# Kernel optimization log

Measured on AMD Instinct MI355X. Metric: run time of the kernel, lower is better.

## Reference

```python
import math
import jax
import jax.numpy as jnp
from jax import lax

D_MODEL = 1024
BATCH = 4
SEQ = 8192
DEPTH = 2

CTX_LEN = 256
GRID_W = 64
D_MIX = D_MODEL
D_FF = 4 * D_MODEL
N_MOD = 6
EPS = 1e-6

HY_WIDTH = D_MIX // 4
HY_ORDER = 2
HY_SHORT = 3
HY_EMB = 33
HY_BANDS = (HY_EMB - 1) // 2
HY_FFN = 64
HY_TARGET = 1e-2
HY_FAST_PCT = 0.3
HY_SLOW_PCT = 1.5
HY_COLS = (HY_ORDER + 1) * HY_WIDTH
HY_FILT_OUT = 2 * HY_ORDER * HY_WIDTH

RET_DK = 64
RET_DV = 64
RET_HEADS = (D_MIX // 4) // RET_DV
RET_CHUNK = 128
RET_COLS = RET_HEADS * (2 * RET_DK + 2 * RET_DV)

MLA_V = 64
MLA_HEADS = (D_MIX // 2) // MLA_V
MLA_NOPE = 64
MLA_ROPE = 32
MLA_QK = MLA_NOPE + MLA_ROPE
MLA_Q_LORA = D_MODEL // 4
MLA_KV_LORA = D_MODEL // 8
MLA_COLS = MLA_Q_LORA + MLA_KV_LORA + MLA_ROPE
ROPE_BASE = 10000.0
ATTN_BLOCK = 128

IN_COLS = HY_COLS + RET_COLS + MLA_COLS


def rms_norm(x, gain):
    xf = x.astype(jnp.float32)
    y = xf * lax.rsqrt(jnp.mean(xf * xf, axis=-1, keepdims=True) + EPS)
    return (y * gain.astype(jnp.float32)).astype(x.dtype)


def modulate(x, gain, shift, scale):
    return rms_norm(x, gain) * (1 + scale) + shift


def ada_terms(cond, w, b):
    m = jax.nn.silu(cond) @ w + b
    return jnp.split(m[..., None, :], N_MOD, axis=-1)


def squared_relu_mlp(h, w1, w2):
    return jnp.square(jax.nn.relu(h @ w1)) @ w2


def short_conv(u, w, b):
    L = u.shape[1]
    pad = HY_SHORT // 2
    up = jnp.pad(u, ((0, 0), (pad, pad), (0, 0)))
    out = b
    for j in range(HY_SHORT):
        out = out + up[:, j:j + L] * w[j]
    return out


def hyena_filter_spectrum(L, w1, b1, sin_freq, w2, b2, w3):
    f32 = jnp.float32
    t = jnp.linspace(0.0, 1.0, L, dtype=f32)[:, None]
    bands = jnp.linspace(1e-4, HY_BANDS - 1, HY_BANDS, dtype=f32)[None, :]
    ang = (2.0 * math.pi / L) * jnp.arange(L, dtype=f32)[:, None] * bands
    z = jnp.concatenate([t, jnp.cos(ang), -jnp.sin(ang)], axis=-1)
    h = jnp.sin(sin_freq[0] * (z @ w1 + b1))
    h = jnp.sin(sin_freq[1] * (h @ w2 + b2))
    h = (h @ w3).reshape(L, 2, HY_ORDER, HY_WIDTH)
    max_decay = math.log(HY_TARGET) / HY_FAST_PCT
    min_decay = math.log(HY_TARGET) / HY_SLOW_PCT
    deltas = jnp.abs(jnp.linspace(min_decay, max_decay, HY_WIDTH, dtype=f32))
    h = h * jnp.exp(-t[:, :, None, None] * deltas)
    fwd, bwd = h[:, 0], h[:, 1]
    kern = jnp.concatenate([(fwd[0] + bwd[0])[None], fwd[1:], jnp.zeros_like(fwd[:1]), bwd[1:][::-1]], axis=0)
    kern = kern / jnp.sum(jnp.abs(kern), axis=0, keepdims=True)
    return jnp.fft.rfft(kern, axis=0)


def long_conv(z, kf, bias):
    L = z.shape[1]
    zf = z.astype(jnp.float32)
    y = jnp.fft.irfft(jnp.fft.rfft(zf, n=2 * L, axis=1) * kf, n=2 * L, axis=1)[:, :L]
    return (y + zf * bias).astype(z.dtype)


def hyena_mixer(u, conv_w, conv_b, w1, b1, sin_freq, w2, b2, w3, bias):
    f32 = jnp.float32
    L = u.shape[1]
    u = short_conv(u, conv_w, conv_b)
    x1, x2, v = jnp.split(u, 3, axis=-1)
    kf = hyena_filter_spectrum(L, w1.astype(f32), b1.astype(f32), sin_freq.astype(f32),
                               w2.astype(f32), b2.astype(f32), w3.astype(f32))
    bias = bias.astype(f32)
    z = x1 * long_conv(v, kf[:, 0], bias[0])
    return x2 * long_conv(z, kf[:, 1], bias[1])


def retention_heads(cols):
    B, L, _ = cols.shape
    hk, hv = RET_HEADS * RET_DK, RET_HEADS * RET_DV
    q, k, v, g = jnp.split(cols, [hk, 2 * hk, 2 * hk + hv], axis=-1)
    to_heads = lambda a, d: a.reshape(B, L, RET_HEADS, d).transpose(0, 2, 1, 3)
    return to_heads(q, RET_DK), to_heads(k, RET_DK) * RET_DK ** -0.5, to_heads(v, RET_DV), g


def retention_final_state(k, v, log_gamma):
    L = k.shape[2]
    w = jnp.exp(log_gamma[:, None] * (L - 1 - jnp.arange(L, dtype=jnp.float32)))
    return jnp.einsum('bhld,bhle,hl->bhde', k.astype(jnp.float32), v.astype(jnp.float32), w)


def retention_chunkwise(q, k, v, log_gamma, s0):
    f32 = jnp.float32
    B, H, L, dk = q.shape
    dv = v.shape[-1]
    C = RET_CHUNK
    N = L // C
    qc = q.astype(f32).reshape(B, H, N, C, dk)
    kc = k.astype(f32).reshape(B, H, N, C, dk)
    vc = v.astype(f32).reshape(B, H, N, C, dv)
    pos = jnp.arange(C, dtype=f32)
    lg = log_gamma[:, None]
    diff = pos[:, None] - pos[None, :]
    decay = jnp.where(diff >= 0, jnp.exp(lg[:, :, None] * jnp.maximum(diff, 0.0)), 0.0)
    scores = jnp.einsum('bhncd,bhnmd->bhncm', qc, kc) * decay[:, None]
    inner = jnp.einsum('bhncm,bhnme->bhnce', scores, vc)
    zeta = jnp.exp(lg * (C - 1 - pos))
    xi = jnp.exp(lg * (pos + 1))
    chunk_kv = jnp.einsum('bhnmd,bhnme,hm->nbhde', kc, vc, zeta)
    g_chunk = jnp.exp(log_gamma * C)[:, None, None]

    def step(s, kv):
        return g_chunk * s + kv, s

    _, s_prev = lax.scan(step, s0.astype(f32), chunk_kv)
    cross = jnp.einsum('bhncd,nbhde,hc->bhnce', qc, s_prev, xi)
    return (inner + cross).reshape(B, H, L, dv)


def retention_bidir(q, k, v, lg_f, lg_b, s_f, s_b):
    flip = lambda a: jnp.flip(a, axis=2)
    out_f = retention_chunkwise(q, k, v, lg_f, s_f)
    out_b = flip(retention_chunkwise(flip(q), flip(k), flip(v), lg_b, s_b))
    return out_f + out_b


def retention_output(o, g):
    B, H, L, dv = o.shape
    o = o * lax.rsqrt(jnp.mean(o * o, axis=-1, keepdims=True) + EPS)
    o = o.transpose(0, 2, 1, 3).reshape(B, L, H * dv).astype(g.dtype)
    return jax.nn.silu(g) * o


def axial_rope_tables(L, dtype):
    f32 = jnp.float32
    rows = L // GRID_W
    row = jnp.repeat(jnp.arange(rows), GRID_W).astype(f32)
    col = jnp.tile(jnp.arange(GRID_W), rows).astype(f32)
    n_freq = MLA_ROPE // 4
    inv = ROPE_BASE ** (-jnp.arange(n_freq, dtype=f32) / n_freq)
    ang_r = row[:, None] * inv
    ang_c = col[:, None] * inv
    return tuple(a[:, None, :].astype(dtype) for a in
                 (jnp.cos(ang_r), jnp.sin(ang_r), jnp.cos(ang_c), jnp.sin(ang_c)))


def rotate(x, cos, sin):
    x1, x2 = jnp.split(x, 2, axis=-1)
    return jnp.concatenate([x1 * cos - x2 * sin, x1 * sin + x2 * cos], axis=-1)


def apply_axial_rope(x, cos_r, sin_r, cos_c, sin_c):
    xr, xc = jnp.split(x, 2, axis=-1)
    return jnp.concatenate([rotate(xr, cos_r, sin_r), rotate(xc, cos_c, sin_c)], axis=-1)


def mla_split(cols):
    return jnp.split(cols, [MLA_Q_LORA, MLA_Q_LORA + MLA_KV_LORA], axis=-1)


def mla_queries(c_q, q_norm_g, w_uq, rope):
    B, L, _ = c_q.shape
    q = (rms_norm(c_q, q_norm_g) @ w_uq).reshape(B, L, MLA_HEADS, MLA_QK)
    q_nope, q_rope = q[..., :MLA_NOPE], q[..., MLA_NOPE:]
    if rope is not None:
        q_rope = apply_axial_rope(q_rope, *rope)
    return jnp.concatenate([q_nope, q_rope], axis=-1) * MLA_QK ** -0.5


def mla_keys_values(c_kv, k_rope, kv_norm_g, w_ukv, rope):
    B, L, _ = c_kv.shape
    kv = (rms_norm(c_kv, kv_norm_g) @ w_ukv).reshape(B, L, MLA_HEADS, MLA_NOPE + MLA_V)
    k_nope, v = kv[..., :MLA_NOPE], kv[..., MLA_NOPE:]
    k_rope = k_rope[:, :, None, :]
    if rope is not None:
        k_rope = apply_axial_rope(k_rope, *rope)
    k = jnp.concatenate([k_nope, jnp.broadcast_to(k_rope, (B, L, MLA_HEADS, MLA_ROPE))], axis=-1)
    return k, v


def block_softmax_attention(q, k, v):
    B, Lq, H, dq = q.shape
    nb = Lq // ATTN_BLOCK
    qb = jnp.moveaxis(q.reshape(B, nb, ATTN_BLOCK, H, dq), 1, 0)

    def one_block(qi):
        s = jnp.einsum('bqhd,bkhd->bhqk', qi, k, preferred_element_type=jnp.float32)
        p = jax.nn.softmax(s, axis=-1).astype(v.dtype)
        return jnp.einsum('bhqk,bkhd->bqhd', p, v)

    o = lax.map(one_block, qb)
    return jnp.moveaxis(o, 0, 1).reshape(B, Lq, H * v.shape[-1])


def trunk_layer(x, xc, c, c_ctx, rope, p, last):
    f32 = jnp.float32
    sh1, sc1, ga1, sh2, sc2, ga2 = ada_terms(c, p['w_ada'], p['b_ada'])
    csh1, csc1, cga1, csh2, csc2, cga2 = ada_terms(c_ctx, p['w_ada'], p['b_ada'])

    u = modulate(x, p['norm1_g'], sh1, sc1) @ p['w_in']
    uc = modulate(xc, p['norm1_g'], csh1, csc1) @ p['w_in']
    u_hy, u_ret, u_mla = jnp.split(u, [HY_COLS, HY_COLS + RET_COLS], axis=-1)
    uc_hy, uc_ret, uc_mla = jnp.split(uc, [HY_COLS, HY_COLS + RET_COLS], axis=-1)
    hy_params = (p['hy_conv_w'], p['hy_conv_b'], p['hy_ffn_w1'], p['hy_ffn_b1'], p['hy_sin_freq'],
                 p['hy_ffn_w2'], p['hy_ffn_b2'], p['hy_ffn_w3'], p['hy_bias'])

    hy = hyena_mixer(u_hy, *hy_params)

    lg = jnp.log1p(-jnp.exp(p['ret_log_decay'].astype(f32)))
    q, k, v, g = retention_heads(u_ret)
    cq, ck, cv, cg = retention_heads(uc_ret)
    s_f = retention_final_state(ck, cv, lg[0])
    s_b = retention_final_state(jnp.flip(ck, axis=2), jnp.flip(cv, axis=2), lg[1])
    ret = retention_output(retention_bidir(q, k, v, lg[0], lg[1], s_f, s_b), g)

    lcq, lckv, lkr = mla_split(u_mla)
    ccq, cckv, ckr = mla_split(uc_mla)
    k_ctx, v_ctx = mla_keys_values(cckv, ckr, p['mla_kv_norm_g'], p['mla_w_ukv'], None)
    k_lat, v_lat = mla_keys_values(lckv, lkr, p['mla_kv_norm_g'], p['mla_w_ukv'], rope)
    q_lat = mla_queries(lcq, p['mla_q_norm_g'], p['mla_w_uq'], rope)
    att = block_softmax_attention(q_lat, jnp.concatenate([k_lat, k_ctx], axis=1),
                                  jnp.concatenate([v_lat, v_ctx], axis=1))

    x = x + ga1 * (jnp.concatenate([hy, ret, att], axis=-1) @ p['w_out'])
    x = x + ga2 * squared_relu_mlp(modulate(x, p['norm2_g'], sh2, sc2), p['mlp_w1'], p['mlp_w2'])

    if not last:
        hy_c = hyena_mixer(uc_hy, *hy_params)
        zero = jnp.zeros_like(s_f)
# ... rest of the reference not shown
```

## Files before the change

### kernel.hip

```cpp
#include <hip/hip_runtime.h>
#include <hip/hip_cooperative_groups.h>
namespace cg = cooperative_groups;

#ifndef MULTI_LAUNCH
#define MULTI_LAUNCH 0
#endif

#define DI __device__ __forceinline__
#define NI __device__ __noinline__
typedef unsigned short u16;
typedef short bf16x8 __attribute__((ext_vector_type(8)));
typedef float f32x16 __attribute__((ext_vector_type(16)));
typedef __bf16 bf2_t __attribute__((ext_vector_type(2)));
typedef unsigned u32x4 __attribute__((ext_vector_type(4)));
#define MFMA32(a, b, c) __builtin_amdgcn_mfma_f32_32x32x16_bf16((a), (b), (c), 0, 0, 0)

constexpr int NB = 4, SEQ = 8192, LCTX = 256, DM = 1024, DFF = 4096;
constexpr int TLAT = NB * SEQ;
constexpr int TALL = TLAT + NB * LCTX;
constexpr int NIN = 2208, NINP = 2304;
constexpr int LKEY = SEQ + LCTX;
constexpr int NCH = 66;
constexpr int SMEM_BYTES = 73728;
#ifndef SUBSEL
// ... 185 lines not shown
  for (int i = 0; i < 64; i++) acc2 += __shfl(h1, i) * w2[i * 64 + lane];
  h2out[(size_t)pos * 64 + lane] = sinf(p.in[I_HSF][l * 128 + 64 + lane] * acc2);
}

DI void phase_norm(const Params& p, int l, int which, int nrows, bool with_filter) {
  const int lane = tidx() & 63, wid = tidx() >> 6;
  const bool first = (l == 0 && which == 1);
  const int n_norm = nrows >> 3;
  const int n_fa = with_filter ? (8192 / 4 + (l == 0 ? 256 / 4 : 0)) : 0;
  const float* gsrc = p.in[which == 1 ? I_N1G : I_N2G] + l * 1024;
  u16* H = (u16*)(p.ws + OFF_H);
  for (int it = blockIdx.x; it < n_norm + n_fa; it += gridDim.x) {
    if (it < n_norm) {
      int row = it * 8 + wid * 2;
      const float* src;
      int cond;
      if (row < TLAT) { src = (first ? p.in[I_X] : p.out) + (size_t)row * 1024; cond = row >> 13; }
      else { src = (first ? p.in[I_CTX] : (const float*)(p.ws + OFF_XC)) + (size_t)(row - TLAT) * 1024; cond = 4; }
      const float* m = (const float*)(p.ws + OFF_MOD) + (size_t)(l * 5 + cond) * 6144 + (which == 1 ? 0 : 3072);
      float4 v[8];
      float ssq0 = 0.f, ssq1 = 0.f;
#pragma unroll
      for (int i = 0; i < 4; i++) {
        v[i] = *(const float4*)(src + i * 256 + lane * 4);
        v[4 + i] = *(const float4*)(src + 1024 + i * 256 + lane * 4);
      }
#pragma unroll
      for (int i = 0; i < 4; i++) {
        ssq0 += v[i].x * v[i].x + v[i].y * v[i].y + v[i].z * v[i].z + v[i].w * v[i].w;
        ssq1 += v[4 + i].x * v[4 + i].x + v[4 + i].y * v[4 + i].y + v[4 + i].z * v[4 + i].z + v[4 + i].w * v[4 + i].w;
      }
      ssq0 = wave_sum(ssq0); ssq1 = wave_sum(ssq1);
      float rstd0 = rsqrtf(ssq0 * (1.f / 1024.f) + 1e-6f), rstd1 = rsqrtf(ssq1 * (1.f / 1024.f) + 1e-6f);
#pragma unroll
      for (int i = 0; i < 4; i++) {
        int col = i * 256 + lane * 4;
        float4 g = *(const float4*)(gsrc + col), sh = *(const float4*)(m + col), sc = *(const float4*)(m + 1024 + col);
        float gx = g.x * (1.f + sc.x), gy = g.y * (1.f + sc.y), gz = g.z * (1.f + sc.z), gw = g.w * (1.f + sc.w);
        *(uint2*)(H + (size_t)row * 1024 + col) = make_uint2(pack2(v[i].x * rstd0 * gx + sh.x, v[i].y * rstd0 * gy + sh.y),
                                                             pack2(v[i].z * rstd0 * gz + sh.z, v[i].w * rstd0 * gw + sh.w));
        *(uint2*)(H + (size_t)(row + 1) * 1024 + col) = make_uint2(pack2(v[4 + i].x * rstd1 * gx + sh.x, v[4 + i].y * rstd1 * gy + sh.y),
                                                                   pack2(v[4 + i].z * rstd1 * gz + sh.z, v[4 + i].w * rstd1 * gw + sh.w));
      }
    } else {
      int q = it - n_norm;
      if (q < 2048) filt_a_item(p, l, 8192, (float*)(p.ws + OFF_H2F), q * 4 + wid);
      else filt_a_item(p, l, 256, (float*)(p.ws + OFF_H2C), (q - 2048) * 4 + wid);
    }
  }
}

constexpr int GLD = 40;
constexpr int GBUF = (256 + 128) * GLD;
template <bool ROWNORM, bool TR0, bool TR1, class Epi>
DI void gemm_tile(const u16* __restrict__ A, int lda, const u16* __restrict__ Bt, int ldb, int K, int m0, int n0,
                  const u16* __restrict__ at_src, int at_kt, char* smem, Epi epi) {
  u16* Ls = (u16*)smem;
  float* rs = (float*)(Ls + 2 * GBUF);
  int tid_o = tidx();
  const int tid = tid_o, lane = tid & 63, wid = tid >> 6, wm = wid >> 1, wn = wid & 1, r = lane & 31, h = lane >> 5;
  const bool trans = (TR0 == TR1) ? TR0 : (wn ? TR1 : TR0);
  f32x16 acc[4][2];
#pragma unroll
  for (int mi = 0; mi < 4; mi++)
#pragma unroll
    for (int ni = 0; ni < 2; ni++)
#pragma unroll
      for (int e = 0; e < 16; e++) acc[mi][ni][e] = 0.f;
  u32x4 ra0[4], rb0[2], ra1[4], rb1[2];
  float ssq[4];
#pragma unroll
  for (int i = 0; i < 4; i++) ssq[i] = 0.f;
  const int nk = K >> 5;
  const int lrow = tid >> 2, lkc = tid & 3;
  const int tch = tid & 31, ttc = tid >> 5;
  const bool has_at = at_src != nullptr;
#define GEMM_GLOAD(KT, RA, RB)                                                                                              \
  {                                                                                                                         \
    const int kt_ = (KT);                                                                                                   \
    if (has_at && kt_ < at_kt) {                                                                                            \
      _Pragma("unroll") for (int i = 0; i < 4; i++) RA[i] = *(const u32x4*)(at_src + (size_t)(kt_ * 32 + tch) * 8192 + (ttc + 8 * i) * 8); \
    } else {                                                                                                                \
      _Pragma("unroll") for (int i = 0; i < 4; i++) RA[i] = *(const u32x4*)(A + (size_t)(m0 + lrow + 64 * i) * lda + kt_ * 32 + lkc * 8);  \
    }                                                                                                                       \
    _Pragma("unroll") for (int i = 0; i < 2; i++) RB[i] = *(const u32x4*)(Bt + (size_t)(n0 + lrow + 64 * i) * ldb + kt_ * 32 + lkc * 8);   \
  }
#define GEMM_LWRITE(KT, RA, RB)                                                                                             \
  {                                                                                                                         \
    const int kt_ = (KT);                                                                                                   \
    u16* As_ = Ls + (kt_ & 1) * GBUF;                                                                                       \
    u16* Bs_ = As_ + 256 * GLD;                                                                                             \
    if (has_at && kt_ < at_kt) {                                                                                            \
      _Pragma("unroll") for (int i = 0; i < 4; i++)                                                                         \
        _Pragma("unroll") for (int j = 0; j < 8; j++) As_[((ttc + 8 * i) * 8 + j) * GLD + tch] = bfu(RA[i], j);             \
    } else {                                                                                                                \
      _Pragma("unroll") for (int i = 0; i < 4; i++) *(u32x4*)(As_ + (lrow + 64 * i) * GLD + lkc * 8) = RA[i];               \
    }                                                                                                                       \
    _Pragma("unroll") for (int i = 0; i < 2; i++) *(u32x4*)(Bs_ + (lrow + 64 * i) * GLD + lkc * 8) = RB[i];                 \
    if (ROWNORM) {                                                                                                          \
      _Pragma("unroll") for (int i = 0; i < 4; i++)                                                                         \
        _Pragma("unroll") for (int j = 0; j < 8; j++) { float x = bfe(RA[i], j); ssq[i] += x * x; }                         \
    }                                                                                                                       \
  }
#define GEMM_COMPUTE(KT)                                                                                                    \
  {                                                                                                                         \
    const u16* As = Ls + ((KT) & 1) * GBUF;                                                                                 \
    const u16* Bs = As + 256 * GLD;                                                                                         \
    _Pragma("unroll") for (int ks = 0; ks < 2; ks++) {                                                                      \
      __builtin_amdgcn_sched_barrier(0);                                                                                    \
      bf16x8 a[4], b[2];                                                                                                    \
      _Pragma("unroll") for (int mi = 0; mi < 4; mi++) a[mi] = *(const bf16x8*)(As + (wm * 128 + mi * 32 + r) * GLD + ks * 16 + h * 8); \
      _Pragma("unroll") for (int ni = 0; ni < 2; ni++) b[ni] = *(const bf16x8*)(Bs + (wn * 64 + ni * 32 + r) * GLD + ks * 16 + h * 8);  \
      if (!trans) {                                                                                                         \
        _Pragma("unroll") for (int mi = 0; mi < 4; mi++)                                                                    \
          _Pragma("unroll") for (int ni = 0; ni < 2; ni++) acc[mi][ni] = MFMA32(a[mi], b[ni], acc[mi][ni]);                 \
      } else {                                                                                                              \
        _Pragma("unroll") for (int mi = 0; mi < 4; mi++)                                                                    \
          _Pragma("unroll") for (int ni = 0; ni < 2; ni++) acc[mi][ni] = MFMA32(b[ni], a[mi], acc[mi][ni]);                 \
      }                                                                                                                     \
    }                                                                                                                       \
  }
  GEMM_GLOAD(0, ra0, rb0)
  GEMM_GLOAD(1, ra1, rb1)
  GEMM_LWRITE(0, ra0, rb0)
  __syncthreads();
  for (int kt = 0; kt < nk; kt += 2) {
    GEMM_LWRITE(kt + 1, ra1, rb1)
    if (kt + 2 < nk) { GEMM_GLOAD(kt + 2, ra0, rb0) GEMM_GLOAD(kt + 3, ra1, rb1) }
    GEMM_COMPUTE(kt)
    __syncthreads();
    if (kt + 2 < nk) GEMM_LWRITE(kt + 2, ra0, rb0)
    GEMM_COMPUTE(kt + 1)
    __syncthreads();
  }
#undef GEMM_COMPUTE
#undef GEMM_GLOAD
#undef GEMM_LWRITE
  if (ROWNORM) {
    float* rsp = rs + 256;
    {
      const int t2 = tidx();
#pragma unroll
      for (int i = 0; i < 4; i++) rsp[((t2 >> 2) + 64 * i) * 4 + (t2 & 3)] = ssq[i];
    }
    __syncthreads();
    {
      const int t3 = tidx();
      float4 q = *(const float4*)(rsp + t3 * 4);
      rs[t3] = rsqrtf((q.x + q.y + q.z + q.w) / (float)K + 1e-6f);
    }
    __syncthreads();
  }
#define EPI_CALL(mi, ni) epi(m0 + wm * 128 + (mi) * 32, n0 + wn * 64 + (ni) * 32, acc[mi][ni], rs);
  EPI_CALL(0, 0) EPI_CALL(0, 1) EPI_CALL(1, 0) EPI_CALL(1, 1) EPI_CALL(2, 0) EPI_CALL(2, 1) EPI_CALL(3, 0) EPI_CALL(3, 1)
#undef EPI_CALL
  __syncthreads();
}

DI void phase_win(const Params& p, int l, char* smem) {
  const u16* H = (const u16*)(p.ws + OFF_H);
  const u16* W = (const u16*)(p.ws + OFF_W + (size_t)l * WL_SIZE + WL_WIN);
  u16* UT = (u16*)(p.ws + OFF_UT);
  u16* UTC = (u16*)(p.ws + OFF_UTC);
  u16* RET = (u16*)(p.ws + OFF_RET);
  u16* CQ = (u16*)(p.ws + OFF_CQ);
  u16* CKV = (u16*)(p.ws + OFF_CKV);
  u16* KF = (u16*)(p.ws + OFF_KF);
  const int lane = tidx() & 63, r = lane & 31, h = lane >> 5;
  const int total = 132 * 18;
  for (int it = blockIdx.x; it < total; it += gridDim.x) {
    int mt = it / 18, nt = it - mt * 18;
    int m0 = mt * 256, n0 = nt * 128;
    if (nt < 6) {
      gemm_tile<false, true, true>(H, 1024, W, 1024, 1024, m0, n0, nullptr, 0, smem,
        [&](int bm, int bn, const f32x16& acc, const float*) __attribute__((always_inline)) {
        const int lz_ = tidx() & 63, r = lz_ & 31, h = lz_ >> 5;
          int row = bm + r, b, t, key, cond;
          row_info(row, b, t, key, cond);
          u16* dstp = row < TLAT ? UT + ((size_t)(b * 768)) * SEQ + t : UTC + ((size_t)(b * 768)) * LCTX + t;
          int strd = row < TLAT ? SEQ : LCTX;
#pragma unroll
          for (int reg = 0; reg < 16; reg++) dstp[(size_t)(bn + crow(reg, h)) * strd] = f2bf(acc[reg]);
        });
    } else {
      gemm_tile<false, false, false>(H, 1024, W, 1024, 1024, m0, n0, nullptr, 0, smem,
        [&](int bm, int bn, const f32x16& acc, const float*) __attribute__((always_inline)) {
        const int lz_ = tidx() & 63, r = lz_ & 31, h = lz_ >> 5;
        if (nt < 14) {

          int col = bn + r - 768;
          float sc = (col >= 256 && col < 512) ? 0.125f : 1.f;
#pragma unroll
          for (int reg = 0; reg < 16; reg++) RET[(size_t)(bm + crow(reg, h)) * 1024 + col] = f2bf(acc[reg] * sc);
        } else if (nt < 16) {
          int col = bn + r - 1792;
#pragma unroll
          for (int reg = 0; reg < 16; reg++) CQ[(size_t)(bm + crow(reg, h)) * 256 + col] = f2bf(acc[reg]);
        } else if (nt == 16) {
          int col = bn + r - 2048;
#pragma unroll
          for (int reg = 0; reg < 16; reg++) CKV[(size_t)(bm + crow(reg, h)) * 128 + col] = f2bf(acc[reg]);
        } else if (bn == 2176) {
#pragma unroll
          for (int reg = 0; reg < 16; reg++) {
            int row = bm + crow(reg, h), b, t, key, cond;
            row_info(row, b, t, key, cond);
            float v = acc[reg];
            float vr = rope_apply((const float2*)(p.ws + OFF_ROPE), v, r, t);
            if (row < TLAT) v = vr;
            u16 o = f2bf(v);
#pragma unroll
            for (int hh = 0; hh < 8; hh++) KF[((size_t)(b * 8 + hh) * LKEY + key) * 96 + 64 + r] = o;
          }
        }
      });
    }
  }
}

DI void ret_gammas(const Params& p, int l, int hh, float& lgf, float& lgb) {
  lgf = log1pf(-expf(p.in[I_RLD][l * 8 + hh]));
  lgb = log1pf(-expf(p.in[I_RLD][l * 8 + 4 + hh]));
}
DI void ret_kv_item(const Params& p, int l, int b, int hh, int ci, char* smem) {
  const u16* RET = (const u16*)(p.ws + OFF_RET);
  float* ST = (float*)(p.ws + OFF_ST);
  u16* KfT = (u16*)smem;
  u16* KbT = KfT + 64 * 136;
  u16* VsT = KbT + 64 * 136;
  int tid_o = tidx();
  asm volatile("" : "+v"(tid_o));
  const int tid = tid_o, lane = tid & 63, wid = tid >> 6, r = lane & 31, h = lane >> 5;
  float lgf, lgb;
  ret_gammas(p, l, hh, lgf, lgb);
  const int row0 = chunk_row0(b, ci);
#pragma unroll
  for (int i = 0; i < 4; i++) {
    int id = tid + 256 * i, m = id >> 3, dc = id & 7;
    u32x4 kv = *(const u32x4*)(RET + (size_t)(row0 + m) * 1024 + 256 + hh * 64 + dc * 8);
    u32x4 vv = *(const u32x4*)(RET + (size_t)(row0 + m) * 1024 + 512 + hh * 64 + dc * 8);
    float zf = __expf(lgf * (float)(127 - m)), zb = __expf(lgb * (float)m);
#pragma unroll
    for (int j = 0; j < 8; j++) {
      float kval = bfe(kv, j);
      KfT[(dc * 8 + j) * 136 + m] = f2bf(kval * zf);
      KbT[(dc * 8 + j) * 136 + m] = f2bf(kval * zb);
      VsT[(dc * 8 + j) * 136 + m] = bfu(vv, j);
    }
  }
  __syncthreads();
  const int dir = wid >> 1, dh = wid & 1;
  const u16* Asrc = dir ? KbT : KfT;
  f32x16 c0, c1;
#pragma unroll
  for (int e = 0; e < 16; e++) { c0[e] = 0.f; c1[e] = 0.f; }
#pragma unroll
  for (int ks = 0; ks < 8; ks++) {
    bf16x8 a = *(const bf16x8*)(Asrc + (dh * 32 + r) * 136 + ks * 16 + h * 8);
    bf16x8 b0 = *(const bf16x8*)(VsT + (r) * 136 + ks * 16 + h * 8);
    bf16x8 b1 = *(const bf16x8*)(VsT + (32 + r) * 136 + ks * 16 + h * 8);
    c0 = MFMA32(a, b0, c0);
    c1 = MFMA32(a, b1, c1);
  }
  float* dst = ST + ((size_t)((dir * 4 + b) * 4 + hh) * NCH + ci) * 4096;
#pragma unroll
  for (int reg = 0; reg < 16; reg++) {
    int d = dh * 32 + crow(reg, h);
    dst[d * 64 + r] = c0[reg];
// ... 163 lines not shown
  fft_dif(X, TW, tid);
#pragma unroll 2
  for (int i = 0; i < 32; i++) { int n = tidx() + 256 * i; KS[n] = X[PX(n)]; }
  __syncthreads();
#pragma unroll 2
  for (int i = 0; i < 32; i++) { int n = tidx() + 256 * i; float2 w = TW[n]; float2 kp = KS[8192 + n]; float d = (kp.x - kp.y) * inv; X[PX(n)] = make_float2(d * w.x, d * w.y); }
  __syncthreads();
  fft_dif(X, TW, tid);
#pragma unroll 2
  for (int i = 0; i < 32; i++) { int n = tidx() + 256 * i; KS[8192 + n] = X[PX(n)]; }
  __syncthreads();
}

DI void filt_ctx_item(const Params& p, int l, int o, int c, char* smem) {
  float* red = (float*)smem;
  const float* H2 = (const float*)(p.ws + OFF_H2C);
  float* KC = (float*)(p.ws + OFF_KC) + (size_t)(o * 256 + c) * 512;
  int tid_o = tidx();
  asm volatile("" : "+v"(tid_o));
  const int n = tid_o;
  const float min_decay = -3.0701134573253944f, max_decay = -15.350567286626972f;
  const float delta = fabsf(min_decay + (float)c * ((max_decay - min_decay) / 255.f));
  float f = 0.f, bsum = 0.f;
  for (int j = 0; j < 64; j++) {
    float hv = H2[n * 64 + j];
    f += hv * p.in[I_HW3][((size_t)l * 64 + j) * 1024 + o * 256 + c];
    bsum += hv * p.in[I_HW3][((size_t)l * 64 + j) * 1024 + 512 + o * 256 + c];
  }
  float win = expf(-((float)n / 255.f) * delta);
  f *= win; bsum *= win;
  float part = n == 0 ? fabsf(f + bsum) : fabsf(f) + fabsf(bsum);
  part = wave_sum(part);
  __syncthreads();
  if ((n & 63) == 0) red[n >> 6] = part;
  __syncthreads();
  float inv = 1.f / (red[0] + red[1] + red[2] + red[3]);
  if (n == 0) { KC[256] = (f + bsum) * inv; KC[0] = 0.f; }
  else { KC[256 + n] = f * inv; KC[256 - n] = bsum * inv; }
  __syncthreads();
}

DI void phase_p3(const Params& p, int l, char* smem) {
  const int lane = tidx() & 63, r = lane & 31, h = lane >> 5;
  const int n_uq = (l == 0 ? 132 : 128) * 6, n_ukv = 132 * 8, n_r1 = 16 * NCH, n_ff = 512, n_fc = (l == 0 ? 512 : 0);
  const int total = n_uq + n_ukv + n_r1 + n_ff + n_fc;
  const char* wl = p.ws + OFF_W + (size_t)l * WL_SIZE;
  u16* Q = (u16*)(p.ws + OFF_Q);
  u16* KF = (u16*)(p.ws + OFF_KF);
  u16* VT = (u16*)(p.ws + OFF_VT);
  for (int it = blockIdx.x; it < total; it += gridDim.x) {
    int q = it;
    if (q < n_uq) {
      int mt = q / 6, nt = q - mt * 6;
      if (SUB_ON(0)) gemm_tile<true, false, false>((const u16*)(p.ws + OFF_CQ), 256, (const u16*)(wl + WL_WUQ), 256, 256, mt * 256, nt * 128, nullptr, 0, smem,
        [&](int bm, int bn, const f32x16& acc, const float* rs) __attribute__((always_inline)) {
        const int lz_ = tidx() & 63, r = lz_ & 31, h = lz_ >> 5;
          int col = bn + r;
          int j = col % 96;
          const float qscale = 0.10206207261596577f * 1.4426950408889634f;
#pragma unroll
          for (int reg = 0; reg < 16; reg++) {
            int row = bm + crow(reg, h);
            float v = acc[reg] * rs[row - mt * 256];
            if (j >= 64) {
              int b, t, key, cond;
              row_info(row, b, t, key, cond);
              float vr = rope_apply((const float2*)(p.ws + OFF_ROPE), v, r, t);
              if (row < TLAT) v = vr;
            }
            Q[(size_t)row * 768 + col] = f2bf(v * qscale);
          }
        });
    } else if ((q -= n_uq) < n_ukv) {
      int mt = q >> 3, nt = q & 7;
      if (nt < 4) {
        if (SUB_ON(1)) gemm_tile<true, false, false>((const u16*)(p.ws + OFF_CKV), 128, (const u16*)(wl + WL_WUKV), 128, 128, mt * 256, nt * 128, nullptr, 0, smem,
          [&](int bm, int bn, const f32x16& acc, const float* rs) __attribute__((always_inline)) {
        const int lz_ = tidx() & 63, r = lz_ & 31, h = lz_ >> 5;
            int hd = bn >> 6, j = (bn & 63) + r;
#pragma unroll
            for (int reg = 0; reg < 16; reg++) {
              int row = bm + crow(reg, h), b, t, key, cond;
              row_info(row, b, t, key, cond);
              KF[((size_t)(b * 8 + hd) * LKEY + key) * 96 + j] = f2bf(acc[reg] * rs[row - mt * 256]);
            }
          });
      } else {
        if (SUB_ON(1)) gemm_tile<true, true, true>((const u16*)(p.ws + OFF_CKV), 128, (const u16*)(wl + WL_WUKV), 128, 128, mt * 256, nt * 128, nullptr, 0, smem,
          [&](int bm, int bn, const f32x16& acc, const float* rs) __attribute__((always_inline)) {
        const int lz_ = tidx() & 63, r = lz_ & 31, h = lz_ >> 5;
            int row = bm + r, b, t, key, cond;
            row_info(row, b, t, key, cond);
            float rr = rs[row - mt * 256];
            int hd = (bn - 512) >> 6, e0 = (bn - 512) & 63;
            u16* dstp = VT + ((size_t)(b * 8 + hd) * 64 + e0) * LKEY + key;
#pragma unroll
            for (int reg = 0; reg < 16; reg++) dstp[(size_t)crow(reg, h) * LKEY] = f2bf(acc[reg] * rr);
          });
      }
    } else if ((q -= n_ukv) < n_r1) {
      int bh = q / NCH, ci = q - bh * NCH;
      if (SUB_ON(2)) ret_kv_item(p, l, bh >> 2, bh & 3, ci, smem);
    } else if ((q -= n_r1) < n_ff) {
      if (SUB_ON(3)) filt_fft_item(p, l, q >> 8, q & 255, smem);
    } else {
      q -= n_ff;
      if (SUB_ON(4)) filt_ctx_item(p, l, q >> 8, q & 255, smem);
    }
  }
}

DI void phase_scan(const Params& p, int l) {
  float* ST = (float*)(p.ws + OFF_ST);
  for (int idx = blockIdx.x * 256 + tidx(); idx < 2 * 16 * 4096; idx += gridDim.x * 256) {
    int dir = idx >> 16, bh = (idx >> 12) & 15, el = idx & 4095, hh = bh & 3;
    float* base = ST + (size_t)((dir * 16 + bh) * NCH) * 4096 + el;
    float lg = log1pf(-expf(p.in[I_RLD][l * 8 + dir * 4 + hh]));
    float gC = expf(lg * 128.f);
    float s = 0.f;
    if (dir == 0) {
      for (int ci = 0; ci < NCH; ci++) { float tmp = base[(size_t)ci * 4096]; base[(size_t)ci * 4096] = s; s = gC * s + tmp; }
    } else {
      for (int ci = 1; ci >= 0; ci--) { float tmp = base[(size_t)ci * 4096]; base[(size_t)ci * 4096] = s; s = gC * s + tmp; }
      for (int ci = NCH - 1; ci >= 2; ci--) { float tmp = base[(size_t)ci * 4096]; base[(size_t)ci * 4096] = s; s = gC * s + tmp; }
    }
  }
}

DI void attn_item(const Params& p, int b, int hh, int qrow0, int key0, int nkeys, char* smem) {
  u16* Ks = (u16*)smem;
  u16* Vs = Ks + 64 * 104;
  const u16* Q = (const u16*)(p.ws + OFF_Q);
  const u16* KF = (const u16*)(p.ws + OFF_KF);
  const u16* VT = (const u16*)(p.ws + OFF_VT);
  u16* MIX = (u16*)(p.ws + OFF_H);
  int tid_o = tidx();
  asm volatile("" : "+v"(tid_o));
  const int tid = tid_o, lane = tid & 63, wid = tid >> 6, r = lane & 31, h = lane >> 5;
  const int qrow = qrow0 + wid * 32 + r;
  bf16x8 qf[6];
#pragma unroll
  for (int ks = 0; ks < 6; ks++) qf[ks] = *(const bf16x8*)(Q + (size_t)qrow * 768 + hh * 96 + ks * 16 + h * 8);
  f32x16 o0, o1;
#pragma unroll
  for (int e = 0; e < 16; e++) { o0[e] = 0.f; o1[e] = 0.f; }
  float m = 0.f, lsum = 0.f;
  const u32x4* kbase = (const u32x4*)(KF + ((size_t)(b * 8 + hh) * LKEY + key0) * 96);
  const u16* vbase = VT + (size_t)(b * 8 + hh) * 64 * LKEY + key0;
  u32x4 rk[3], rv[2];
  const int nt = nkeys >> 6;
// ... 389 lines not shown
  for (int s = 0; s < 256; s++) a += k0s[n - s + 256] * vs[s];
  float z = x1 * (a + v * p.in[I_HBIAS][(l * 2 + 0) * 256 + c]);
  zs[n] = z;
  __syncthreads();
  float a2 = 0.f;
  for (int s = 0; s < 256; s++) a2 += k1s[n - s + 256] * zs[s];
  float y = x2 * (a2 + z * p.in[I_HBIAS][(l * 2 + 1) * 256 + c]);
  MIX[(size_t)(TLAT + b * LCTX + n) * 1024 + c] = f2bf(y);
  __syncthreads();
}

DI void phase_p4(const Params& p, int l, char* smem, int submask = 15) {
  const int n_al = 2048, n_ac = (l == 0 ? 64 : 0), n_hy = 512, n_r3 = (l == 0 ? 16 * NCH : 16 * 64), n_hc = (l == 0 ? 1024 : 0);
  const int total = n_al + n_ac + n_hy + n_r3 + n_hc;
  for (int it = blockIdx.x; it < total; it += gridDim.x) {
    int q = it;
    if (q < n_al) {
      int b = q >> 9, hh = (q >> 6) & 7, qb = q & 63;
      if (SUB_ON(0) && (submask & 1)) attn_item(p, b, hh, b * SEQ + qb * 128, 0, LKEY, smem);
    } else if ((q -= n_al) < n_ac) {
      int b = q >> 4, hh = (q >> 1) & 7, qb = q & 1;
      if (SUB_ON(0) && (submask & 1)) attn_item(p, b, hh, TLAT + b * LCTX + qb * 128, SEQ, LCTX, smem);
    } else if ((q -= n_ac) < n_hy) {
      if (SUB_ON(1) && (submask & 2)) hyena_item(p, l, q >> 1, q & 1, smem);
    } else if ((q -= n_hy) < n_r3) {
      int bh, ci;
      if (l == 0) { bh = q / NCH; ci = q - bh * NCH; } else { bh = q >> 6; ci = 2 + (q & 63); }
      if (SUB_ON(2) && (submask & 4)) ret_out_item(p, l, bh >> 2, bh & 3, ci, smem);
    } else {
      q -= n_r3;
      if (SUB_ON(3) && (submask & 8)) hyena_ctx_item(p, l, q >> 8, q & 255, smem);
    }
  }
}

DI void phase_res_gemm(const Params& p, int l, int which  , char* smem) {
  const char* wl = p.ws + OFF_W + (size_t)l * WL_SIZE;
  const u16* A = (const u16*)(p.ws + (which == 1 ? OFF_H : OFF_ACT));
  const int K = which == 1 ? 1024 : 4096;
  const u16* Bt = (const u16*)(wl + (which == 1 ? WL_WOUT : WL_W2));
  const bool first = (l == 0 && which == 1);
  const float* mod = (const float*)(p.ws + OFF_MOD);
  float* XC = (float*)(p.ws + OFF_XC);
  const int n_lat = 128 * 8, n_split = (l == 0 ? 32 * 16 : 0);
  for (int it = blockIdx.x; it < n_lat + n_split; it += gridDim.x) {
    if (it < n_lat) {
      int mt = it >> 3, nt = it & 7;
      int m0 = mt * 256;
      const u16* at = nullptr;
      if (which == 1) at = (const u16*)(p.ws + OFF_CQ) + (size_t)((m0 >> 13) * 256) * SEQ + (m0 & 8191);
      const float* ga = mod + (size_t)(l * 5 + (m0 >> 13)) * 6144 + (which == 1 ? 2048 : 5120);
      const float* src = first ? p.in[I_X] : p.out;
      float* dst = p.out;
      gemm_tile<false, false, false>(A, K, Bt, K, K, m0, nt * 128, at, 8, smem,
        [&](int bm, int bn, const f32x16& acc, const float*) __attribute__((always_inline)) {
          const int lz_ = tidx() & 63, r = lz_ & 31, h = lz_ >> 5;
          int col = bn + r;
          float g = ga[col];
#pragma unroll
          for (int reg = 0; reg < 16; reg++) {
            size_t idx = (size_t)(bm + crow(reg, h)) * 1024 + col;
            dst[idx] = src[idx] + g * acc[reg];
          }
        });
    } else {
      int q = it - n_lat;
      int tile = q >> 4, kc = q & 15;
      int mt = 128 + (tile >> 3), nt = tile & 7;
      int kchunk = K >> 4, k0 = kc * kchunk;
      const float* ga = mod + (size_t)(l * 5 + 4) * 6144 + (which == 1 ? 2048 : 5120);
      float* dst = XC - (size_t)TLAT * 1024;
      gemm_tile<false, false, false>(A + k0, K, Bt + k0, K, kchunk, mt * 256, nt * 128, nullptr, 0, smem,
        [&](int bm, int bn, const f32x16& acc, const float*) __attribute__((always_inline)) {
          const int lz_ = tidx() & 63, r = lz_ & 31, h = lz_ >> 5;
          int col = bn + r;
          float g = ga[col];
#pragma unroll
          for (int reg = 0; reg < 16; reg++) unsafeAtomicAdd(dst + (size_t)(bm + crow(reg, h)) * 1024 + col, g * acc[reg]);
        });
    }
  }
}

DI void phase_mlp1(const Params& p, int l, char* smem) {
  const int lane = tidx() & 63, r = lane & 31, h = lane >> 5;
  const int nmt = (l == 0 ? 132 : 128);
  const u16* A = (const u16*)(p.ws + OFF_H);
  const u16* Bt = (const u16*)(p.ws + OFF_W + (size_t)l * WL_SIZE + WL_W1);
  u16* ACT = (u16*)(p.ws + OFF_ACT);
  const int total = nmt * 32;
  for (int it = blockIdx.x; it < total; it += gridDim.x) {
    int mt = it >> 5, nt = it & 31;
    gemm_tile<false, false, false>(A, 1024, Bt, 1024, 1024, mt * 256, nt * 128, nullptr, 0, smem,
      [&](int bm, int bn, const f32x16& acc, const float*) __attribute__((always_inline)) {
        const int lz_ = tidx() & 63, r = lz_ & 31, h = lz_ >> 5;
        int col = bn + r;
#pragma unroll
        for (int reg = 0; reg < 16; reg++) {
          float v = fmaxf(acc[reg], 0.f);
          ACT[(size_t)(bm + crow(reg, h)) * 4096 + col] = f2bf(v * v);
        }
      });
  }
}

DI void phase_final(const Params& p) {
  const int lane = tidx() & 63, wid = tidx() >> 6;
  const float* g = p.in[I_FNG];
  for (int it = blockIdx.x; it < TLAT / 8; it += gridDim.x) {
    float* row = p.out + (size_t)(it * 8 + wid * 2) * 1024;
    float4 v[8];
    float ssq0 = 0.f, ssq1 = 0.f;
#pragma unroll
    for (int i = 0; i < 4; i++) { v[i] = *(const float4*)(row + i * 256 + lane * 4); v[4 + i] = *(const float4*)(row + 1024 + i * 256 + lane * 4); }
#pragma unroll
    for (int i = 0; i < 4; i++) {
      ssq0 += v[i].x * v[i].x + v[i].y * v[i].y + v[i].z * v[i].z + v[i].w * v[i].w;
      ssq1 += v[4 + i].x * v[4 + i].x + v[4 + i].y * v[4 + i].y + v[4 + i].z * v[4 + i].z + v[4 + i].w * v[4 + i].w;
    }
    ssq0 = wave_sum(ssq0); ssq1 = wave_sum(ssq1);
    float r0 = rsqrtf(ssq0 * (1.f / 1024.f) + 1e-6f), r1 = rsqrtf(ssq1 * (1.f / 1024.f) + 1e-6f);
#pragma unroll
    for (int i = 0; i < 4; i++) {
      float4 gg = *(const float4*)(g + i * 256 + lane * 4);
      *(float4*)(row + i * 256 + lane * 4) = make_float4(v[i].x * r0 * gg.x, v[i].y * r0 * gg.y, v[i].z * r0 * gg.z, v[i].w * r0 * gg.w);
      *(float4*)(row + 1024 + i * 256 + lane * 4) = make_float4(v[4 + i].x * r1 * gg.x, v[4 + i].y * r1 * gg.y, v[4 + i].z * r1 * gg.z, v[4 + i].w * r1 * gg.w);
    }
  }
}


#define XB_TMO      128
#define XB_XCNT(j)  (256  + 64 * (j))
#define XB_XSUB(j)  (1280 + 64 * (j))
#define XB_XGEN(j)  (2304 + 64 * (j))
#define XB_TOP      3328
#define XB_TOPGEN   3392
#define XCD_BAR_WORDS 3456
#define XB_SPIN_CAP (1u << 22)
#define LAS __attribute__((address_space(3)))
DI unsigned xb_ld(unsigned* p) { return __hip_atomic_load(p, __ATOMIC_RELAXED, __HIP_MEMORY_SCOPE_AGENT); }
DI unsigned xb_add(unsigned* p, unsigned v) { return __hip_atomic_fetch_add(p, v, __ATOMIC_RELAXED, __HIP_MEMORY_SCOPE_AGENT); }
DI unsigned xb_xcc_id() { return (unsigned)__builtin_amdgcn_s_getreg((3 << 11) | 20) & 0xFu; }
#define XB_SPIN(cond, bar) do { unsigned _sp = 0; while (cond) { __builtin_amdgcn_s_sleep(1); \
    if ((++_sp & 255u) == 0u) { if (xb_ld(&(bar)[XB_TMO])) break; if (_sp > XB_SPIN_CAP) { atomicAdd(&(bar)[XB_TMO], 1u); break; } } } } while (0)
struct XcdBarrier { unsigned* bar; unsigned x; volatile LAS unsigned* st; };
DI XcdBarrier xcd_barrier_post(unsigned* bar, volatile LAS unsigned* st) {
  XcdBarrier b; b.bar = bar; b.x = xb_xcc_id(); b.st = st;
  if (threadIdx.x == 0) (void)xb_add(&bar[XB_XCNT(b.x)], 1u);
  return b;
}
DI void xcd_barrier_complete(unsigned* bar, unsigned x, unsigned& nloc, unsigned& nx) {
  const unsigned G = gridDim.x * gridDim.y * gridDim.z;
  unsigned sum, cnt, mine, sp = 0u;
  for (;;) {
// ... 112 lines not shown
```

Measured before the change: 6.354 ms.

## Stage GEMM epilogues through shared memory for coalesced vectorized global stores

Adds staged epilogue modes to the shared GEMM tile. Accumulators are written to LDS (row-major, transposed, or fp32 in two passes) and then stored to global memory as 16-byte vectors. This replaces the scattered per-element 2- and 4-byte stores in the input-projection, MLA up-projection, MLP1 and residual-output epilogues. The cost is extra LDS traffic and barriers, plus a relocated row-norm scratch area that must not overlap the staging buffer.

New measurement: 6.060 ms. -4.6%, faster.

```diff
diff --git a/kernel.hip b/kernel.hip
--- a/kernel.hip
+++ b/kernel.hip
@@ -261,11 +261,11 @@
 
 constexpr int GLD = 40;
 constexpr int GBUF = (256 + 128) * GLD;
-template <bool ROWNORM, bool TR0, bool TR1, class Epi>
+template <bool ROWNORM, bool TR0, bool TR1, int OUT, class Epi, class DF>
 DI void gemm_tile(const u16* __restrict__ A, int lda, const u16* __restrict__ Bt, int ldb, int K, int m0, int n0,
-                  const u16* __restrict__ at_src, int at_kt, char* smem, Epi epi) {
+                  const u16* __restrict__ at_src, int at_kt, char* smem, Epi epi, DF df) {
   u16* Ls = (u16*)smem;
-  float* rs = (float*)(Ls + 2 * GBUF);
+  float* rs = (float*)(smem + 69632);
   int tid_o = tidx();
   const int tid = tid_o, lane = tid & 63, wid = tid >> 6, wm = wid >> 1, wn = wid & 1, r = lane & 31, h = lane >> 5;
   const bool trans = (TR0 == TR1) ? TR0 : (wn ? TR1 : TR0);
@@ -346,7 +346,7 @@
 #undef GEMM_GLOAD
 #undef GEMM_LWRITE
   if (ROWNORM) {
-    float* rsp = rs + 256;
+    float* rsp = (float*)smem;
     {
       const int t2 = tidx();
 #pragma unroll
@@ -360,10 +360,74 @@
     }
     __syncthreads();
   }
+  if constexpr (OUT == 0) {
 #define EPI_CALL(mi, ni) epi(m0 + wm * 128 + (mi) * 32, n0 + wn * 64 + (ni) * 32, acc[mi][ni], rs);
-  EPI_CALL(0, 0) EPI_CALL(0, 1) EPI_CALL(1, 0) EPI_CALL(1, 1) EPI_CALL(2, 0) EPI_CALL(2, 1) EPI_CALL(3, 0) EPI_CALL(3, 1)
+    EPI_CALL(0, 0) EPI_CALL(0, 1) EPI_CALL(1, 0) EPI_CALL(1, 1) EPI_CALL(2, 0) EPI_CALL(2, 1) EPI_CALL(3, 0) EPI_CALL(3, 1)
 #undef EPI_CALL
-  __syncthreads();
+    __syncthreads();
+  } else if constexpr (OUT == 1) {
+    u16* S = (u16*)smem;
+#define EPI_STAGE(mi, ni)                                                                                                   \
+    _Pragma("unroll") for (int reg = 0; reg < 16; reg++) {                                                                   \
+      int lr = wm * 128 + (mi) * 32 + crow(reg, h), lc = wn * 64 + (ni) * 32 + r;                                           \
+      S[lr * 136 + lc] = f2bf(epi(m0 + lr, n0 + lc, acc[mi][ni][reg], rs));                                                 \
+    }
+    EPI_STAGE(0, 0) EPI_STAGE(0, 1) EPI_STAGE(1, 0) EPI_STAGE(1, 1) EPI_STAGE(2, 0) EPI_STAGE(2, 1) EPI_STAGE(3, 0) EPI_STAGE(3, 1)
+#undef EPI_STAGE
+    __syncthreads();
+    {
+      const int t2 = tidx();
+#pragma unroll 4
+      for (int i = 0; i < 16; i++) {
+        int id = t2 + 256 * i, lr = id >> 4, c = id & 15;
+        u16* d = df(m0 + lr, n0 + c * 8);
+        if (d) *(u32x4*)d = *(const u32x4*)(S + lr * 136 + c * 8);
+      }
+    }
+    __syncthreads();
+  } else if constexpr (OUT == 2) {
+    u16* S = (u16*)smem;
+#define EPI_STAGE(mi, ni)                                                                                                   \
+    _Pragma("unroll") for (int reg = 0; reg < 16; reg++) {                                                                   \
+      int lr = wm * 128 + (mi) * 32 + r, lc = wn * 64 + (ni) * 32 + crow(reg, h);                                           \
+      S[lc * 264 + lr] = f2bf(epi(m0 + lr, n0 + lc, acc[mi][ni][reg], rs));                                                 \
+    }
+    EPI_STAGE(0, 0) EPI_STAGE(0, 1) EPI_STAGE(1, 0) EPI_STAGE(1, 1) EPI_STAGE(2, 0) EPI_STAGE(2, 1) EPI_STAGE(3, 0) EPI_STAGE(3, 1)
+#undef EPI_STAGE
+    __syncthreads();
+    {
+      const int t2 = tidx();
+#pragma unroll 4
+      for (int i = 0; i < 16; i++) {
+        int id = t2 + 256 * i, lc = id >> 5, t8 = id & 31;
+        u16* d = df(m0 + t8 * 8, n0 + lc);
+        if (d) *(u32x4*)d = *(const u32x4*)(S + lc * 264 + t8 * 8);
+      }
+    }
+    __syncthreads();
+  } else {
+    float* S = (float*)smem;
+#pragma unroll
+    for (int pass = 0; pass < 2; pass++) {
+      if (wm == pass) {
+#define EPI_STAGE(mi, ni)                                                                                                   \
+        _Pragma("unroll") for (int reg = 0; reg < 16; reg++) S[((mi) * 32 + crow(reg, h)) * 132 + wn * 64 + (ni) * 32 + r] = acc[mi][ni][reg];
+        EPI_STAGE(0, 0) EPI_STAGE(0, 1) EPI_STAGE(1, 0) EPI_STAGE(1, 1) EPI_STAGE(2, 0) EPI_STAGE(2, 1) EPI_STAGE(3, 0) EPI_STAGE(3, 1)
+#undef EPI_STAGE
+      }
+      __syncthreads();
+      {
+        const int t2 = tidx();
+#pragma unroll 4
+        for (int i = 0; i < 16; i++) {
+          int id = t2 + 256 * i, lr = id >> 5, c4 = id & 31;
+          float4 a = *(const float4*)(S + lr * 132 + c4 * 4);
+          df(m0 + pass * 128 + lr, n0 + c4 * 4, a);
+        }
+      }
+      __syncthreads();
+    }
+  }
 }
 
 DI void phase_win(const Params& p, int l, char* smem) {
@@ -381,48 +445,43 @@
     int mt = it / 18, nt = it - mt * 18;
     int m0 = mt * 256, n0 = nt * 128;
     if (nt < 6) {
-      gemm_tile<false, true, true>(H, 1024, W, 1024, 1024, m0, n0, nullptr, 0, smem,
-        [&](int bm, int bn, const f32x16& acc, const float*) __attribute__((always_inline)) {
-        const int lz_ = tidx() & 63, r = lz_ & 31, h = lz_ >> 5;
-          int row = bm + r, b, t, key, cond;
+      gemm_tile<false, true, true, 2>(H, 1024, W, 1024, 1024, m0, n0, nullptr, 0, smem,
+        [&](int row, int col, float v, const float*) __attribute__((always_inline)) { return v; },
+        [&](int row, int col) __attribute__((always_inline)) -> u16* {
+          int b, t, key, cond;
           row_info(row, b, t, key, cond);
-          u16* dstp = row < TLAT ? UT + ((size_t)(b * 768)) * SEQ + t : UTC + ((size_t)(b * 768)) * LCTX + t;
-          int strd = row < TLAT ? SEQ : LCTX;
-#pragma unroll
-          for (int reg = 0; reg < 16; reg++) dstp[(size_t)(bn + crow(reg, h)) * strd] = f2bf(acc[reg]);
+          return row < TLAT ? UT + ((size_t)(b * 768 + col)) * SEQ + t : UTC + ((size_t)(b * 768 + col)) * LCTX + t;
         });
     } else {
-      gemm_tile<false, false, false>(H, 1024, W, 1024, 1024, m0, n0, nullptr, 0, smem,
-        [&](int bm, int bn, const f32x16& acc, const float*) __attribute__((always_inline)) {
-        const int lz_ = tidx() & 63, r = lz_ & 31, h = lz_ >> 5;
-        if (nt < 14) {
-
-          int col = bn + r - 768;
-          float sc = (col >= 256 && col < 512) ? 0.125f : 1.f;
-#pragma unroll
-          for (int reg = 0; reg < 16; reg++) RET[(size_t)(bm + crow(reg, h)) * 1024 + col] = f2bf(acc[reg] * sc);
-        } else if (nt < 16) {
-          int col = bn + r - 1792;
-#pragma unroll
-          for (int reg = 0; reg < 16; reg++) CQ[(size_t)(bm + crow(reg, h)) * 256 + col] = f2bf(acc[reg]);
-        } else if (nt == 16) {
-          int col = bn + r - 2048;
-#pragma unroll
-          for (int reg = 0; reg < 16; reg++) CKV[(size_t)(bm + crow(reg, h)) * 128 + col] = f2bf(acc[reg]);
-        } else if (bn == 2176) {
-#pragma unroll
-          for (int reg = 0; reg < 16; reg++) {
-            int row = bm + crow(reg, h), b, t, key, cond;
-            row_info(row, b, t, key, cond);
-            float v = acc[reg];
-            float vr = rope_apply((const float2*)(p.ws + OFF_ROPE), v, r, t);
-            if (row < TLAT) v = vr;
-            u16 o = f2bf(v);
-#pragma unroll
-            for (int hh = 0; hh < 8; hh++) KF[((size_t)(b * 8 + hh) * LKEY + key) * 96 + 64 + r] = o;
-          }
-        }
-      });
+      if (nt < 17) {
+        gemm_tile<false, false, false, 1>(H, 1024, W, 1024, 1024, m0, n0, nullptr, 0, smem,
+          [&](int row, int col, float v, const float*) __attribute__((always_inline)) {
+            return (col >= 768 + 256 && col < 768 + 512) ? v * 0.125f : v;
+          },
+          [&](int row, int col) __attribute__((always_inline)) -> u16* {
+            if (nt < 14) return RET + (size_t)row * 1024 + (col - 768);
+            if (nt < 16) return CQ + (size_t)row * 256 + (col - 1792);
+            return CKV + (size_t)row * 128 + (col - 2048);
+          });
+      } else {
+        gemm_tile<false, false, false, 0>(H, 1024, W, 1024, 1024, m0, n0, nullptr, 0, smem,
+          [&](int bm, int bn, const f32x16& acc, const float*) __attribute__((always_inline)) {
+            const int lz_ = tidx() & 63, r = lz_ & 31, h = lz_ >> 5;
+            if (bn == 2176) {
+#pragma unroll
+              for (int reg = 0; reg < 16; reg++) {
+                int row = bm + crow(reg, h), b, t, key, cond;
+                row_info(row, b, t, key, cond);
+                float v = acc[reg];
+                float vr = rope_apply((const float2*)(p.ws + OFF_ROPE), v, r, t);
+                if (row < TLAT) v = vr;
+                u16 o = f2bf(v);
+#pragma unroll
+                for (int hh = 0; hh < 8; hh++) KF[((size_t)(b * 8 + hh) * LKEY + key) * 96 + 64 + r] = o;
+              }
+            }
+          }, [](int, int) __attribute__((always_inline)) -> u16* { return nullptr; });
+      }
     }
   }
 }
@@ -692,50 +751,36 @@
     int q = it;
     if (q < n_uq) {
       int mt = q / 6, nt = q - mt * 6;
-      if (SUB_ON(0)) gemm_tile<true, false, false>((const u16*)(p.ws + OFF_CQ), 256, (const u16*)(wl + WL_WUQ), 256, 256, mt * 256, nt * 128, nullptr, 0, smem,
-        [&](int bm, int bn, const f32x16& acc, const float* rs) __attribute__((always_inline)) {
-        const int lz_ = tidx() & 63, r = lz_ & 31, h = lz_ >> 5;
-          int col = bn + r;
-          int j = col % 96;
+      if (SUB_ON(0)) gemm_tile<true, false, false, 1>((const u16*)(p.ws + OFF_CQ), 256, (const u16*)(wl + WL_WUQ), 256, 256, mt * 256, nt * 128, nullptr, 0, smem,
+        [&](int row, int col, float v, const float* rs) __attribute__((always_inline)) {
           const float qscale = 0.10206207261596577f * 1.4426950408889634f;
-#pragma unroll
-          for (int reg = 0; reg < 16; reg++) {
-            int row = bm + crow(reg, h);
-            float v = acc[reg] * rs[row - mt * 256];
-            if (j >= 64) {
-              int b, t, key, cond;
-              row_info(row, b, t, key, cond);
-              float vr = rope_apply((const float2*)(p.ws + OFF_ROPE), v, r, t);
-              if (row < TLAT) v = vr;
-            }
-            Q[(size_t)row * 768 + col] = f2bf(v * qscale);
+          v *= rs[row - mt * 256];
+          if ((col % 96) >= 64) {
+            int b, t, key, cond;
+            row_info(row, b, t, key, cond);
+            float vr = rope_apply((const float2*)(p.ws + OFF_ROPE), v, col & 31, t);
+            if (row < TLAT) v = vr;
           }
-        });
+          return v * qscale;
+        },
+        [&](int row, int col) __attribute__((always_inline)) -> u16* { return Q + (size_t)row * 768 + col; });
     } else if ((q -= n_uq) < n_ukv) {
       int mt = q >> 3, nt = q & 7;
       if (nt < 4) {
-        if (SUB_ON(1)) gemm_tile<true, false, false>((const u16*)(p.ws + OFF_CKV), 128, (const u16*)(wl + WL_WUKV), 128, 128, mt * 256, nt * 128, nullptr, 0, smem,
-          [&](int bm, int bn, const f32x16& acc, const float* rs) __attribute__((always_inline)) {
-        const int lz_ = tidx() & 63, r = lz_ & 31, h = lz_ >> 5;
-            int hd = bn >> 6, j = (bn & 63) + r;
-#pragma unroll
-            for (int reg = 0; reg < 16; reg++) {
-              int row = bm + crow(reg, h), b, t, key, cond;
-              row_info(row, b, t, key, cond);
-              KF[((size_t)(b * 8 + hd) * LKEY + key) * 96 + j] = f2bf(acc[reg] * rs[row - mt * 256]);
-            }
+        if (SUB_ON(1)) gemm_tile<true, false, false, 1>((const u16*)(p.ws + OFF_CKV), 128, (const u16*)(wl + WL_WUKV), 128, 128, mt * 256, nt * 128, nullptr, 0, smem,
+          [&](int row, int col, float v, const float* rs) __attribute__((always_inline)) { return v * rs[row - mt * 256]; },
+          [&](int row, int col) __attribute__((always_inline)) -> u16* {
+            int b, t, key, cond;
+            row_info(row, b, t, key, cond);
+            return KF + ((size_t)(b * 8 + (col >> 6)) * LKEY + key) * 96 + (col & 63);
           });
       } else {
-        if (SUB_ON(1)) gemm_tile<true, true, true>((const u16*)(p.ws + OFF_CKV), 128, (const u16*)(wl + WL_WUKV), 128, 128, mt * 256, nt * 128, nullptr, 0, smem,
-          [&](int bm, int bn, const f32x16& acc, const float* rs) __attribute__((always_inline)) {
-        const int lz_ = tidx() & 63, r = lz_ & 31, h = lz_ >> 5;
-            int row = bm + r, b, t, key, cond;
+        if (SUB_ON(1)) gemm_tile<true, true, true, 2>((const u16*)(p.ws + OFF_CKV), 128, (const u16*)(wl + WL_WUKV), 128, 128, mt * 256, nt * 128, nullptr, 0, smem,
+          [&](int row, int col, float v, const float* rs) __attribute__((always_inline)) { return v * rs[row - mt * 256]; },
+          [&](int row, int col) __attribute__((always_inline)) -> u16* {
+            int b, t, key, cond;
             row_info(row, b, t, key, cond);
-            float rr = rs[row - mt * 256];
-            int hd = (bn - 512) >> 6, e0 = (bn - 512) & 63;
-            u16* dstp = VT + ((size_t)(b * 8 + hd) * 64 + e0) * LKEY + key;
-#pragma unroll
-            for (int reg = 0; reg < 16; reg++) dstp[(size_t)crow(reg, h) * LKEY] = f2bf(acc[reg] * rr);
+            return VT + ((size_t)(b * 8 + ((col - 512) >> 6)) * 64 + ((col - 512) & 63)) * LKEY + key;
           });
       }
     } else if ((q -= n_ukv) < n_r1) {
@@ -1231,16 +1276,12 @@
       const float* ga = mod + (size_t)(l * 5 + (m0 >> 13)) * 6144 + (which == 1 ? 2048 : 5120);
       const float* src = first ? p.in[I_X] : p.out;
       float* dst = p.out;
-      gemm_tile<false, false, false>(A, K, Bt, K, K, m0, nt * 128, at, 8, smem,
-        [&](int bm, int bn, const f32x16& acc, const float*) __attribute__((always_inline)) {
-          const int lz_ = tidx() & 63, r = lz_ & 31, h = lz_ >> 5;
-          int col = bn + r;
-          float g = ga[col];
-#pragma unroll
-          for (int reg = 0; reg < 16; reg++) {
-            size_t idx = (size_t)(bm + crow(reg, h)) * 1024 + col;
-            dst[idx] = src[idx] + g * acc[reg];
-          }
+      gemm_tile<false, false, false, 3>(A, K, Bt, K, K, m0, nt * 128, at, 8, smem,
+        [](int, int, float v, const float*) __attribute__((always_inline)) { return v; },
+        [&](int row, int col, float4 a) __attribute__((always_inline)) {
+          size_t idx = (size_t)row * 1024 + col;
+          float4 x = *(const float4*)(src + idx), g = *(const float4*)(ga + col);
+          *(float4*)(dst + idx) = make_float4(x.x + g.x * a.x, x.y + g.y * a.y, x.z + g.z * a.z, x.w + g.w * a.w);
         });
     } else {
       int q = it - n_lat;
@@ -1249,14 +1290,14 @@
       int kchunk = K >> 4, k0 = kc * kchunk;
       const float* ga = mod + (size_t)(l * 5 + 4) * 6144 + (which == 1 ? 2048 : 5120);
       float* dst = XC - (size_t)TLAT * 1024;
-      gemm_tile<false, false, false>(A + k0, K, Bt + k0, K, kchunk, mt * 256, nt * 128, nullptr, 0, smem,
+      gemm_tile<false, false, false, 0>(A + k0, K, Bt + k0, K, kchunk, mt * 256, nt * 128, nullptr, 0, smem,
         [&](int bm, int bn, const f32x16& acc, const float*) __attribute__((always_inline)) {
           const int lz_ = tidx() & 63, r = lz_ & 31, h = lz_ >> 5;
           int col = bn + r;
           float g = ga[col];
 #pragma unroll
           for (int reg = 0; reg < 16; reg++) unsafeAtomicAdd(dst + (size_t)(bm + crow(reg, h)) * 1024 + col, g * acc[reg]);
-        });
+        }, [](int, int) __attribute__((always_inline)) -> u16* { return nullptr; });
     }
   }
 }
@@ -1270,16 +1311,9 @@
   const int total = nmt * 32;
   for (int it = blockIdx.x; it < total; it += gridDim.x) {
     int mt = it >> 5, nt = it & 31;
-    gemm_tile<false, false, false>(A, 1024, Bt, 1024, 1024, mt * 256, nt * 128, nullptr, 0, smem,
-      [&](int bm, int bn, const f32x16& acc, const float*) __attribute__((always_inline)) {
-        const int lz_ = tidx() & 63, r = lz_ & 31, h = lz_ >> 5;
-        int col = bn + r;
-#pragma unroll
-        for (int reg = 0; reg < 16; reg++) {
-          float v = fmaxf(acc[reg], 0.f);
-          ACT[(size_t)(bm + crow(reg, h)) * 4096 + col] = f2bf(v * v);
-        }
-      });
+    gemm_tile<false, false, false, 1>(A, 1024, Bt, 1024, 1024, mt * 256, nt * 128, nullptr, 0, smem,
+      [](int, int, float v, const float*) __attribute__((always_inline)) { float x = fmaxf(v, 0.f); return x * x; },
+      [&](int row, int col) __attribute__((always_inline)) -> u16* { return ACT + (size_t)row * 4096 + col; });
   }
 }
 
```
